# Optimization experiments

Hardware: AMD Instinct MI355X
Metric: run time of the kernel (lower is better)

## Reference

```python
"""One inference step of a hybrid chunk-causal streaming encoder trunk (DEPTH layers).

Each layer is a single mixer sub-layer with parallel head groups (Hymba style):
  h = RMSNorm_pre(x) * (1 + scale(c)) + shift(c)          (adaLN modulation)
  one combined input projection h @ w_in -> columns partitioned into
     stick-breaking group : q, k, v (8 heads x 64) and a SiLU gate (512)
     MLA group            : c_q (384), c_kv (256), shared rotary key (32), SiLU gate (512)
  stick-breaking attention (strictly per-frame causal, no positional encoding)
  multi-head latent attention (block-causal chunk mask, CHUNK = 64, decoupled rotary key)
  branch outputs * SiLU(gate), concatenated -> one output projection w_out
  y = x + gate(c) * RMSNorm_post(out)                   (sandwich norm, adaLN gate)

Inputs:
  x_prompt (BATCH, SEQ, D_MODEL), x_sample (DEC_BATCH, DEC_SEQ, D_MODEL)
  cache_sb_k, cache_sb_v   (DEPTH, DEC_BATCH, PAST_LEN, SB_HEADS, SB_HEAD_DIM)
  cache_mla_ckv            (DEPTH, DEC_BATCH, PAST_LEN, KV_LORA_RANK)   normalised latent
  cache_mla_krope          (DEPTH, DEC_BATCH, PAST_LEN, MLA_ROPE_DIM)   rotated shared key
  c_prompt (BATCH, D_MODEL), c_sample (DEC_BATCH, D_MODEL)
  weights, each with a leading DEPTH axis.
Output tuple:
  (y_prompt (BATCH, SEQ, D_MODEL),
   y_sample (DEC_BATCH, DEC_SEQ, D_MODEL),
   new_sb_k_prompt   (DEPTH, BATCH, SEQ, SB_HEADS, SB_HEAD_DIM),
   new_sb_v_prompt   (DEPTH, BATCH, SEQ, SB_HEADS, SB_HEAD_DIM),
   new_ckv_prompt    (DEPTH, BATCH, SEQ, KV_LORA_RANK),
   new_krope_prompt  (DEPTH, BATCH, SEQ, MLA_ROPE_DIM),
   new_sb_k_sample   (DEPTH, DEC_BATCH, DEC_SEQ, SB_HEADS, SB_HEAD_DIM),
   new_sb_v_sample   (DEPTH, DEC_BATCH, DEC_SEQ, SB_HEADS, SB_HEAD_DIM),
   new_ckv_sample    (DEPTH, DEC_BATCH, DEC_SEQ, KV_LORA_RANK),
   new_krope_sample  (DEPTH, DEC_BATCH, DEC_SEQ, MLA_ROPE_DIM))
"""
import jax, jax.numpy as jnp
from jax import lax

D_MODEL = 1024
BATCH = 32
SEQ = 2048
DEPTH = 1
DEC_BATCH = 16
DEC_SEQ = 64
PAST_LEN = 4096

CHUNK = 64
Q_BLOCK = 128
D_MIX = D_MODEL
SB_WIDTH = D_MIX // 2
MLA_WIDTH = D_MIX - SB_WIDTH
SB_HEAD_DIM = 64
SB_HEADS = SB_WIDTH // SB_HEAD_DIM
MLA_V_DIM = 64
MLA_HEADS = MLA_WIDTH // MLA_V_DIM
MLA_NOPE_DIM = 64
MLA_ROPE_DIM = 32
Q_LORA_RANK = 3 * D_MODEL // 8
KV_LORA_RANK = D_MODEL // 4
ROPE_THETA = 10000.0
EPS = 1e-6
IN_SIZES = (SB_WIDTH, SB_WIDTH, SB_WIDTH, SB_WIDTH,
            Q_LORA_RANK, KV_LORA_RANK, MLA_ROPE_DIM, MLA_WIDTH)
IN_COLS = SB_WIDTH * 4 + Q_LORA_RANK + KV_LORA_RANK + MLA_ROPE_DIM + MLA_WIDTH


def rms_norm(x, g):
    xf = x.astype(jnp.float32)
    y = xf * lax.rsqrt(jnp.mean(xf * xf, axis=-1, keepdims=True) + EPS)
    return (y * g.astype(jnp.float32)).astype(x.dtype)


def rope(x, pos):
    r = x.shape[-1]
    inv_freq = ROPE_THETA ** (-jnp.arange(0, r, 2, dtype=jnp.float32) / r)
    ang = pos.astype(jnp.float32)[:, None] * inv_freq[None, :]
    cos = jnp.cos(ang)[:, None, :]
    sin = jnp.sin(ang)[:, None, :]
    xf = x.astype(jnp.float32)
    x1, x2 = xf[..., : r // 2], xf[..., r // 2:]
    return jnp.concatenate([x1 * cos - x2 * sin, x2 * cos + x1 * sin], axis=-1).astype(x.dtype)


def split_cols(a, sizes):
    out, start = [], 0
    for s in sizes:
        out.append(a[..., start:start + s])
        start += s
    return out


def stick_breaking_block(q, k, v, q_pos, k_pos):
    z = jnp.einsum('bqhd,bkhd->bhqk', q, k).astype(jnp.float32) * (SB_HEAD_DIM ** -0.5)
    causal = k_pos[None, :] < q_pos[:, None]
    log_beta = jax.nn.log_sigmoid(z)
    log_rem = jnp.where(causal, log_beta - z, 0.0)
    tail = lax.cumsum(log_rem, axis=3, reverse=True) - log_rem
    w = jnp.where(causal, jnp.exp(log_beta + tail), 0.0)
    return jnp.einsum('bhqk,bkhd->bqhd', w.astype(v.dtype), v)


def mla_block(q_nope, q_rope, k_nope, k_rope, v, q_pos, k_pos):
    s = (jnp.einsum('bqhn,bkhn->bhqk', q_nope, k_nope)
         + jnp.einsum('bqhr,bkr->bhqk', q_rope, k_rope)).astype(jnp.float32)
    s = s * ((MLA_NOPE_DIM + MLA_ROPE_DIM) ** -0.5)
    visible = (k_pos[None, :] // CHUNK) <= (q_pos[:, None] // CHUNK)
    s = jnp.where(visible, s, jnp.finfo(jnp.float32).min)
    p = jax.nn.softmax(s, axis=-1)
    return jnp.einsum('bhqk,bkhv->bqhv', p.astype(v.dtype), v)


def sweep_query_blocks(fn, qs, kvs, q_pos, k_pos):
    b, t = qs[0].shape[0], qs[0].shape[1]
    if t <= Q_BLOCK:
        return fn(*qs, *kvs, q_pos, k_pos)
    n = t // Q_BLOCK
    qs_b = tuple(jnp.moveaxis(a.reshape(b, n, Q_BLOCK, *a.shape[2:]), 1, 0) for a in qs)

    def one(args):
        blk, pos = args
        return fn(*blk, *kvs, pos, k_pos)

    out = lax.map(one, (qs_b, q_pos.reshape(n, Q_BLOCK)))
    return jnp.moveaxis(out, 0, 1).reshape(b, t, *out.shape[3:])


def mixer_layer(x, c, pos, past_sb_k, past_sb_v, past_ckv, past_krope,
                ada_w, ada_b, pre_g, w_in, q_norm_g, w_uq, kv_norm_g, w_ukv, w_out, post_g):
    b, t, _ = x.shape
    mod = jax.nn.silu(c) @ ada_w + ada_b
    shift, scale, gate = jnp.split(mod[:, None, :], 3, axis=-1)
    h = rms_norm(x, pre_g) * (1.0 + scale) + shift
    proj = h @ w_in
    sb_q, sb_k, sb_v, sb_g, c_q, c_kv, k_rope, mla_g = split_cols(proj, IN_SIZES)
    sb_q = sb_q.reshape(b, t, SB_HEADS, SB_HEAD_DIM)
    sb_k = sb_k.reshape(b, t, SB_HEADS, SB_HEAD_DIM)
    sb_v = sb_v.reshape(b, t, SB_HEADS, SB_HEAD_DIM)
    q = (rms_norm(c_q, q_norm_g) @ w_uq).reshape(b, t, MLA_HEADS, MLA_NOPE_DIM + MLA_ROPE_DIM)
    q_nope = q[..., :MLA_NOPE_DIM]
    q_rope = rope(q[..., MLA_NOPE_DIM:], pos)
    c_kv = rms_norm(c_kv, kv_norm_g)
    k_rope = rope(k_rope[:, :, None, :], pos)[:, :, 0, :]
    if past_sb_k is None:
        all_sb_k, all_sb_v, all_ckv, all_krope, k_pos = sb_k, sb_v, c_kv, k_rope, pos
    else:
        past_len = past_sb_k.shape[1]
        all_sb_k = jnp.concatenate([past_sb_k, sb_k], axis=1)
        all_sb_v = jnp.concatenate([past_sb_v, sb_v], axis=1)
        all_ckv = jnp.concatenate([past_ckv, c_kv], axis=1)
        all_krope = jnp.concatenate([past_krope, k_rope], axis=1)
        k_pos = jnp.concatenate([jnp.arange(past_len, dtype=jnp.int32), pos])
    tk = all_ckv.shape[1]
    kv = (all_ckv @ w_ukv).reshape(b, tk, MLA_HEADS, MLA_NOPE_DIM + MLA_V_DIM)
    k_nope, mla_v = kv[..., :MLA_NOPE_DIM], kv[..., MLA_NOPE_DIM:]
    sb_o = sweep_query_blocks(stick_breaking_block, (sb_q,), (all_sb_k, all_sb_v), pos, k_pos)
    mla_o = sweep_query_blocks(mla_block, (q_nope, q_rope), (k_nope, all_krope, mla_v), pos, k_pos)
    mixed = jnp.concatenate([sb_o.reshape(b, t, SB_WIDTH) * jax.nn.silu(sb_g),
                             mla_o.reshape(b, t, MLA_WIDTH) * jax.nn.silu(mla_g)], axis=-1)
    y = x + gate * rms_norm(mixed @ w_out, post_g)
    return y, sb_k, sb_v, c_kv, k_rope


def setup_inputs(seed: int = 0) -> dict:
    key = jax.random.key(seed)
    ks = jax.random.split(key, 20)
    f32 = jnp.float32
    nrm = lambda k, shape, s=1.0: (jax.random.normal(k, shape, f32) * s)
    return {
        "x_prompt": nrm(ks[0], (BATCH, SEQ, D_MODEL)),
        "x_sample": nrm(ks[1], (DEC_BATCH, DEC_SEQ, D_MODEL)),
        "cache_sb_k": nrm(ks[2], (DEPTH, DEC_BATCH, PAST_LEN, SB_HEADS, SB_HEAD_DIM)),
        "cache_sb_v": nrm(ks[3], (DEPTH, DEC_BATCH, PAST_LEN, SB_HEADS, SB_HEAD_DIM)),
        "cache_mla_ckv": nrm(ks[4], (DEPTH, DEC_BATCH, PAST_LEN, KV_LORA_RANK)),
        "cache_mla_krope": nrm(ks[5], (DEPTH, DEC_BATCH, PAST_LEN, MLA_ROPE_DIM)),
        "c_prompt": nrm(ks[6], (BATCH, D_MODEL)),
        "c_sample": nrm(ks[7], (DEC_BATCH, D_MODEL)),
        "ada_w": nrm(ks[8], (DEPTH, D_MODEL, 3 * D_MODEL), D_MODEL ** -0.5),
        "ada_b": nrm(ks[9], (DEPTH, 3 * D_MODEL), 0.01),
        "pre_norm_g": 1.0 + nrm(ks[10], (DEPTH, D_MODEL), 0.01),
        "w_in": nrm(ks[11], (DEPTH, D_MODEL, IN_COLS), D_MODEL ** -0.5),
        "q_norm_g": 1.0 + nrm(ks[12], (DEPTH, Q_LORA_RANK), 0.01),
        "w_uq": nrm(ks[13], (DEPTH, Q_LORA_RANK, MLA_HEADS * (MLA_NOPE_DIM + MLA_ROPE_DIM)), Q_LORA_RANK ** -0.5),
        "kv_norm_g": 1.0 + nrm(ks[14], (DEPTH, KV_LORA_RANK), 0.01),
        "w_ukv": nrm(ks[15], (DEPTH, KV_LORA_RANK, MLA_HEADS * (MLA_NOPE_DIM + MLA_V_DIM)), KV_LORA_RANK ** -0.5),
        "w_out": nrm(ks[16], (DEPTH, D_MIX, D_MODEL), D_MIX ** -0.5),
        "post_norm_g": 1.0 + nrm(ks[17], (DEPTH, D_MODEL), 0.01),
    }


def reference(x_prompt, x_sample, cache_sb_k, cache_sb_v, cache_mla_ckv, cache_mla_krope,
              c_prompt, c_sample, ada_w, ada_b, pre_norm_g, w_in, q_norm_g, w_uq,
              kv_norm_g, w_ukv, w_out, post_norm_g):
    pos_p = jnp.arange(x_prompt.shape[1], dtype=jnp.int32)
    pos_s = cache_sb_k.shape[2] + jnp.arange(x_sample.shape[1], dtype=jnp.int32)
    yp, ys = x_prompt, x_sample
    sk_p, sv_p, ckv_p, kr_p = [], [], [], []
    sk_s, sv_s, ckv_s, kr_s = [], [], [], []
    for l in range(DEPTH):
        w = (ada_w[l], ada_b[l], pre_norm_g[l], w_in[l], q_norm_g[l], w_uq[l],
             kv_norm_g[l], w_ukv[l], w_out[l], post_norm_g[l])
        yp, a, b_, c_, d_ = mixer_layer(yp, c_prompt, pos_p, None, None, None, None, *w)
        sk_p.append(a); sv_p.append(b_); ckv_p.append(c_); kr_p.append(d_)
        ys, a, b_, c_, d_ = mixer_layer(ys, c_sample, pos_s, cache_sb_k[l], cache_sb_v[l],
                                        cache_mla_ckv[l], cache_mla_krope[l], *w)
        sk_s.append(a); sv_s.append(b_); ckv_s.append(c_); kr_s.append(d_)
    return (yp, ys,
            jnp.stack(sk_p), jnp.stack(sv_p), jnp.stack(ckv_p), jnp.stack(kr_p),
            jnp.stack(sk_s), jnp.stack(sv_s), jnp.stack(ckv_s), jnp.stack(kr_s))
```

## Files before the change

### kernel.hip

```cpp
#include <hip/hip_runtime.h>
#include <hip/hip_cooperative_groups.h>
#include <cstdio>
namespace cg = cooperative_groups;

#define DI __device__ __forceinline__
typedef unsigned short u16;
typedef short bf16x8 __attribute__((ext_vector_type(8)));
typedef short s16x4 __attribute__((ext_vector_type(4)));
typedef float f32x4 __attribute__((ext_vector_type(4)));
typedef float f32x16 __attribute__((ext_vector_type(16)));
typedef unsigned u32x4 __attribute__((ext_vector_type(4)));
typedef unsigned u32x2 __attribute__((ext_vector_type(2)));

constexpr int T_P = 2048, T_S = 64, PAST = 4096;
constexpr int NTOK_P = 65536, NTOK = 66560;
constexpr int TKS = PAST + T_S;
constexpr int NKV = NTOK_P + 16 * TKS;
constexpr int IN_COLS = 3232, NPAD = 3328;
constexpr float EPS = 1e-6f;
constexpr float LOG2E = 1.4426950408889634f;
constexpr float QS_SB = 0.125f * LOG2E;
constexpr float QS_MLA = 0.10206207261596575f * LOG2E;
constexpr float SB_DONE = -170.f;

constexpr size_t O_YP = 0, O_YS = 67108864, O_SKP = 68157440, O_SVP = 101711872, O_CKVP = 135266304, O_KRP = 152043520,
                 O_SKS = 154140672, O_SVS = 154664960, O_CKVS = 155189248, O_KRS = 155451392;

constexpr size_t OFF_CTR = 0;
constexpr size_t OFF_MOD = 256;
constexpr size_t OFF_ROPE = OFF_MOD + 589824;
constexpr size_t OFF_WIN = OFF_ROPE + 270336;
constexpr size_t OFF_WUQ = OFF_WIN + 6815744;
constexpr size_t OFF_WUKV = OFF_WUQ + 589824;
constexpr size_t OFF_WOUT = OFF_WUKV + 524288;
constexpr size_t OFF_CQSS = OFF_WOUT + 2097152;
constexpr size_t OFF_ROWSS = OFF_CQSS + 532480;
constexpr size_t OFF_H = OFF_ROWSS + 1064960;
constexpr size_t OFF_GATES = OFF_H + 136314880;
constexpr size_t OFF_SBQ = OFF_GATES + 136314880;
constexpr size_t OFF_SBK = OFF_SBQ + 68157440;
constexpr size_t OFF_SBV = OFF_SBK + 68157440;
constexpr size_t OFF_CQ = OFF_SBV + 68157440;
constexpr size_t OFF_CKV = OFF_CQ + 51118080;
constexpr size_t OFF_KROPE = OFF_CKV + 67633152;
constexpr size_t OFF_QMLA = OFF_KROPE + 8454144;
constexpr size_t OFF_KV = OFF_QMLA + 102236160;
constexpr size_t WS_END = OFF_KV + 270532608;

constexpr int LDS_BYTES = 131072 + 4096;

struct P {
  const float *x_prompt, *x_sample, *cache_sb_k, *cache_sb_v, *cache_ckv, *cache_krope, *c_prompt, *c_sample,
      *ada_w, *ada_b, *pre_g, *w_in, *q_norm_g, *w_uq, *kv_norm_g, *w_ukv, *w_out, *post_g;
  float* out;
  char* ws;
};

DI unsigned pk2(float a, float b) {
  typedef __bf16 bf2 __attribute__((ext_vector_type(2)));
  typedef float f2 __attribute__((ext_vector_type(2)));
  f2 v = {a, b};
  bf2 r = __builtin_convertvector(v, bf2);
  return __builtin_bit_cast(unsigned, r);
}
DI u16 bf1(float a) { return (u16)(pk2(a, 0.f) & 0xffffu); }
DI float bflo(unsigned v) { return __uint_as_float(v << 16); }
DI float bfhi(unsigned v) { return __uint_as_float(v & 0xffff0000u); }
DI float silu_f(float x) { return x / (1.f + __expf(-x)); }
DI float ex2(float x) { return __builtin_amdgcn_exp2f(x); }
DI float lg2(float x) { return __builtin_amdgcn_logf(x); }
DI float wave_sum(float v) {
#pragma unroll
  for (int o = 1; o < 64; o <<= 1) v += __shfl_xor(v, o);
  return v;
}
#define MFMA32(a, b, c) __builtin_amdgcn_mfma_f32_32x32x16_bf16((a), (b), (c), 0, 0, 0)
#define MFMA16(a, b, c) __builtin_amdgcn_mfma_f32_16x16x32_bf16((a), (b), (c), 0, 0, 0)

typedef __attribute__((address_space(3))) s16x4* lds_s16x4_ptr;
DI s16x4 tr_read(const char* ptr) {
  return __builtin_amdgcn_ds_read_tr16_b64_v4i16((lds_s16x4_ptr)(unsigned)(size_t)ptr);
}

DI int win_src_col(int p) {
  if (p < 2432) return p;
  if (p < 2464) return 2688 + (p - 2432);
  if (p < 2560) return -1;
  if (p < 2816) return 2432 + (p - 2560);
  return 2720 + (p - 2816);
}

DI void transpose_w(const float* __restrict__ W, int K, int N, int NP, u16* __restrict__ Wt, const float* __restrict__ kscale,
                    bool perm, int gtid, int gstride) {
  const int nk8 = K / 8;
  for (int e = gtid; e < NP * nk8; e += gstride) {
    const int pcol = e % NP, k8 = e / NP;
    const int c = perm ? win_src_col(pcol) : pcol;
    float v[8];
#pragma unroll
    for (int i = 0; i < 8; ++i) {
      float x = (c >= 0) ? W[(size_t)(k8 * 8 + i) * N + c] : 0.f;
      if (kscale) x *= kscale[k8 * 8 + i];
      v[i] = x;
    }
    u32x4 o = {pk2(v[0], v[1]), pk2(v[2], v[3]), pk2(v[4], v[5]), pk2(v[6], v[7])};
    *(u32x4*)(Wt + (size_t)pcol * K + k8 * 8) = o;
  }
}

DI void mod_job(const P& p, int job, float* lds) {
  const int cc = job % 48, bh = job / 48;
  const int tid = threadIdx.x, lane = tid & 63, w = tid >> 6;
  float* mod = (float*)(p.ws + OFF_MOD);
  __syncthreads();
  for (int e = tid; e < 24 * 1024; e += 512) {
    const int bl = e >> 10, k = e & 1023;
    const int b = bh * 24 + bl;
    const float cv = b < 32 ? p.c_prompt[b * 1024 + k] : p.c_sample[(b - 32) * 1024 + k];
    lds[k * 24 + bl] = silu_f(cv);
  }
  __syncthreads();
  float acc[24];
#pragma unroll
  for (int i = 0; i < 24; ++i) acc[i] = 0.f;
  const int col = cc * 64 + lane;
  for (int k = w * 128; k < w * 128 + 128; ++k) {
    const float wv = p.ada_w[(size_t)k * 3072 + col];
    const f32x4* s4 = (const f32x4*)(lds + k * 24);
#pragma unroll
    for (int q = 0; q < 6; ++q) {
      const f32x4 s = s4[q];
      acc[q * 4 + 0] += s.x * wv; acc[q * 4 + 1] += s.y * wv; acc[q * 4 + 2] += s.z * wv; acc[q * 4 + 3] += s.w * wv;
    }
  }
  __syncthreads();
#pragma unroll
  for (int i = 0; i < 24; ++i) lds[(w * 24 + i) * 64 + lane] = acc[i];
  __syncthreads();
  for (int e = tid; e < 24 * 64; e += 512) {
    const int bl = e >> 6, l = e & 63;
    float s = 0.f;
#pragma unroll
    for (int ww = 0; ww < 8; ++ww) s += lds[(ww * 24 + bl) * 64 + l];
    const int b = bh * 24 + bl, c = cc * 64 + l;
    mod[b * 3072 + c] = s + p.ada_b[c];
  }
  __syncthreads();
}

DI void phase0(const P& p, char* smem) {
  const int tid = threadIdx.x;
  const int gtid = blockIdx.x * 512 + tid, gstride = gridDim.x * 512;
  if (gtid == 0) { *(int*)(p.ws + OFF_CTR) = 0; }
  for (int job = blockIdx.x; job < 96; job += gridDim.x) mod_job(p, job, (float*)smem);
  transpose_w(p.w_in, 1024, IN_COLS, NPAD, (u16*)(p.ws + OFF_WIN), nullptr, true, gtid, gstride);
  transpose_w(p.w_uq, 384, 768, 768, (u16*)(p.ws + OFF_WUQ), p.q_norm_g, false, gtid, gstride);
  transpose_w(p.w_ukv, 256, 1024, 1024, (u16*)(p.ws + OFF_WUKV), nullptr, false, gtid, gstride);
  transpose_w(p.w_out, 1024, 1024, 1024, (u16*)(p.ws + OFF_WOUT), nullptr, false, gtid, gstride);
  {
    u16* ckv = (u16*)(p.ws + OFF_CKV);
    for (int e = gtid; e < 16 * PAST * 32; e += gstride) {
      const int c8 = e & 31, s = (e >> 5) & 4095, b = e >> 17;
      const f32x4* src = (const f32x4*)(p.cache_ckv + ((size_t)(b * PAST + s) * 256 + c8 * 8));
      const f32x4 a = src[0], c = src[1];
      u32x4 o = {pk2(a.x, a.y), pk2(a.z, a.w), pk2(c.x, c.y), pk2(c.z, c.w)};
      *(u32x4*)(ckv + ((size_t)(NTOK + b * PAST + s) * 256 + c8 * 8)) = o;
    }
    u16* kr = (u16*)(p.ws + OFF_KROPE);
    for (int e = gtid; e < 16 * PAST * 4; e += gstride) {
      const int c8 = e & 3, s = (e >> 2) & 4095, b = e >> 14;
      const f32x4* src = (const f32x4*)(p.cache_krope + ((size_t)(b * PAST + s) * 32 + c8 * 8));
      const f32x4 a = src[0], c = src[1];
      u32x4 o = {pk2(a.x, a.y), pk2(a.z, a.w), pk2(c.x, c.y), pk2(c.z, c.w)};
      *(u32x4*)(kr + ((size_t)(NTOK + b * PAST + s) * 32 + c8 * 8)) = o;
    }
  }
// ... 257 lines not shown
            const int row = row0 + ai * 128 + m * 16, rl = rl0 + ai * 128 + m * 16;
            const int ridx = samp ? 2048 + (rl & 63) : (rl & 2047);
            f32x4 o[2];
#pragma unroll
            for (int n = 0; n < 2; ++n) {
              const f32x4 cs = *(const f32x4*)(tab + ridx * 32 + i0 + 4 * n), sn = *(const f32x4*)(tab + ridx * 32 + 16 + i0 + 4 * n);
              const f32x4 mine = acc[ai][1][m][n];
              f32x4 oth; oth.x = __shfl_xor(mine.x, 32); oth.y = __shfl_xor(mine.y, 32); oth.z = __shfl_xor(mine.z, 32); oth.w = __shfl_xor(mine.w, 32);
              o[n] = (fq < 2) ? (mine * cs - oth * sn) : (mine * cs + oth * sn);
            }
            *(f32x4*)(okr + (size_t)rl * 32 + 8 * fq) = o[0]; *(f32x4*)(okr + (size_t)rl * 32 + 8 * fq + 4) = o[1];
            *(u32x4*)(kr + (size_t)row * 32 + 8 * fq) = pack8(o[0], o[1]);
          }
      }
    } else {
      float ss[2][4];
#pragma unroll
      for (int ai = 0; ai < 2; ++ai)
#pragma unroll
        for (int m = 0; m < 4; ++m) ss[ai][m] = (sq4(acc[ai][0][m][0]) + sq4(acc[ai][0][m][1])) + (sq4(acc[ai][1][m][0]) + sq4(acc[ai][1][m][1]));
      rowsum_xch(ss, (LAS float*)(lds + XCH_OFF), wr, wc, fr, fq);
      float* ofb = out_ + (samp ? O_CKVS : O_CKVP) + c8;
      u16* base = (u16*)(ws_ + OFF_CKV) + c8;
      f32x4 gv[2][2];
#pragma unroll
      for (int bj = 0; bj < 2; ++bj)
#pragma unroll
        for (int n = 0; n < 2; ++n) gv[bj][n] = *(const f32x4*)(p.kv_norm_g + bj * 128 + c8 + 4 * n);
#pragma unroll
      for (int ai = 0; ai < 2; ++ai)
#pragma unroll
        for (int m = 0; m < 4; ++m) {
          const float r = rsqrtf(ss[ai][m] * (1.f / 256.f) + EPS);
          float* of = ofb + (size_t)(rl0 + ai * 128 + m * 16) * 256; u16* rp = base + (size_t)(row0 + ai * 128 + m * 16) * 256;
#pragma unroll
          for (int bj = 0; bj < 2; ++bj) {
            const f32x4 a = acc[ai][bj][m][0] * r * gv[bj][0], b = acc[ai][bj][m][1] * r * gv[bj][1];
            *(f32x4*)(of + bj * 128) = a; *(f32x4*)(of + bj * 128 + 4) = b;
            *(u32x4*)(rp + bj * 128) = pack8(a, b);
          }
        }
    }
  }
};

struct EpiG2 {
  static constexpr bool PERM = false;
  P p;
  DI void operator()(const acc_t& acc, const Unit& u, int, int, int, int) const {
    int t_ = threadIdx.x; asm volatile("" : "+v"(t_));
    const int wid_ = __builtin_amdgcn_readfirstlane(t_ >> 6), wr = wid_ >> 2, wc = wid_ & 3, fr = t_ & 15, fq = (t_ >> 4) & 3;
    char* ws_ = p.ws; float* out_ = p.out; asm volatile("" : "+s"(ws_), "+s"(out_));
    (void)out_;
    const bool samp = u.pm >= 256;
    const int row0 = u.pm * 256 + wr * 64 + fr;
    const float* cqss = (const float*)(ws_ + OFF_CQSS);
    const float* tab = (const float*)(ws_ + OFF_ROPE);
    u16* dst = (u16*)(ws_ + OFF_QMLA);
#pragma unroll
    for (int ai = 0; ai < 2; ++ai)
#pragma unroll
      for (int m = 0; m < 4; ++m) {
        const int row = row0 + ai * 128 + m * 16;
        const float r = rsqrtf((cqss[row] + cqss[NTOK + row]) * (1.f / 384.f) + EPS) * QS_MLA;
        const int ridx = samp ? 2048 + ((row - NTOK_P) & 63) : (row & 2047);
#pragma unroll
        for (int bj = 0; bj < 2; ++bj) {
          const int gi = u.pn * 8 + bj * 4 + wc;
          f32x4 x1 = acc[ai][bj][m][0] * r, x2 = acc[ai][bj][m][1] * r;
          if (gi % 3 == 2) {
            const f32x4 cs = *(const f32x4*)(tab + ridx * 32 + 4 * fq), sn = *(const f32x4*)(tab + ridx * 32 + 16 + 4 * fq);
            const f32x4 o1 = x1 * cs - x2 * sn, o2 = x2 * cs + x1 * sn;
            x1 = o1; x2 = o2;
          }
          u16* rp = dst + (size_t)row * 768 + gi * 32 + 4 * fq;
          *(u32x2*)(rp) = (u32x2){pk2(x1.x, x1.y), pk2(x1.z, x1.w)};
          *(u32x2*)(rp + 16) = (u32x2){pk2(x2.x, x2.y), pk2(x2.z, x2.w)};
        }
        __builtin_amdgcn_sched_barrier(0);
      }
  }
};

struct EpiG3 {
  static constexpr bool PERM = true;
  P p;
  DI void operator()(const acc_t& acc, const Unit& u, int, int, int, int) const {
    int t_ = threadIdx.x; asm volatile("" : "+v"(t_));
    const int wid_ = __builtin_amdgcn_readfirstlane(t_ >> 6), wr = wid_ >> 2, wc = wid_ & 3, fr = t_ & 15, fq = (t_ >> 4) & 3;
    char* ws_ = p.ws; float* out_ = p.out; asm volatile("" : "+s"(ws_), "+s"(out_));
    (void)out_;
    u16* base = (u16*)(ws_ + OFF_KV) + u.pn * 256 + wc * 32 + 8 * fq;
    const int row0 = u.pm * 256 + wr * 64 + fr;
#pragma unroll
    for (int ai = 0; ai < 2; ++ai)
#pragma unroll
      for (int m = 0; m < 4; ++m) { u16* rp = base + (size_t)(row0 + ai * 128 + m * 16) * 1024;
#pragma unroll
        for (int bj = 0; bj < 2; ++bj) *(u32x4*)(rp + bj * 128) = pack8(acc[ai][bj][m][0], acc[ai][bj][m][1]); }
  }
};

struct EpiG4 {
  static constexpr bool PERM = true;
  P p; LAS unsigned char* lds;
  DI void operator()(const acc_t& acc, const Unit& u, int, int, int, int) const {
    int t_ = threadIdx.x; asm volatile("" : "+v"(t_));
    const int wid_ = __builtin_amdgcn_readfirstlane(t_ >> 6), wr = wid_ >> 2, wc = wid_ & 3, fr = t_ & 15, fq = (t_ >> 4) & 3;
    char* ws_ = p.ws; float* out_ = p.out; asm volatile("" : "+s"(ws_), "+s"(out_));
    (void)out_;
    const int row0 = u.pm * 256 + wr * 64 + fr;
    float ss[2][4];
#pragma unroll
    for (int ai = 0; ai < 2; ++ai)
#pragma unroll
      for (int m = 0; m < 4; ++m) ss[ai][m] = (sq4(acc[ai][0][m][0]) + sq4(acc[ai][0][m][1])) + (sq4(acc[ai][1][m][0]) + sq4(acc[ai][1][m][1]));
    rowsum_xch(ss, (LAS float*)(lds + XCH_OFF), wr, wc, fr, fq);
    float* rss = (float*)(ws_ + OFF_ROWSS) + (size_t)u.pn * NTOK;
    if (wc == 0 && fq == 0) {
#pragma unroll
      for (int ai = 0; ai < 2; ++ai)
#pragma unroll
        for (int m = 0; m < 4; ++m) rss[row0 + ai * 128 + m * 16] = ss[ai][m];
    }
    u16* base = (u16*)(ws_ + OFF_GATES) + u.pn * 256 + wc * 32 + 8 * fq;
#pragma unroll
    for (int ai = 0; ai < 2; ++ai)
#pragma unroll
      for (int m = 0; m < 4; ++m) { u16* rp = base + (size_t)(row0 + ai * 128 + m * 16) * 1024;
#pragma unroll
        for (int bj = 0; bj < 2; ++bj) *(u32x4*)(rp + bj * 128) = pack8(acc[ai][bj][m][0], acc[ai][bj][m][1]); }
  }
};

DI void gemm_g1(const P& p, char* smem) {
  StaticOrder S; S.init(NTOK, NPAD, gridDim.x, blockIdx.x);
  EpiG1 E{p, (LAS unsigned char*)smem};
  gemm_phase((LAS unsigned char*)smem, (const u16*)(p.ws + OFF_H), (const u16*)(p.ws + OFF_WIN), 1024, S, E);
}
DI void gemm_g23(const P& p, char* smem) {
  { StaticOrder S; S.init(NTOK, 768, gridDim.x, blockIdx.x);
    EpiG2 E{p};
    gemm_phase((LAS unsigned char*)smem, (const u16*)(p.ws + OFF_CQ), (const u16*)(p.ws + OFF_WUQ), 384, S, E); }
  { StaticOrder S; S.init(NKV, 1024, gridDim.x, (blockIdx.x + 128) % gridDim.x);
    EpiG3 E{p};
    gemm_phase((LAS unsigned char*)smem, (const u16*)(p.ws + OFF_CKV), (const u16*)(p.ws + OFF_WUKV), 256, S, E); }
}
DI void gemm_g4(const P& p, char* smem) {
  StaticOrder S; S.init(NTOK, 1024, gridDim.x, blockIdx.x);
  EpiG4 E{p, (LAS unsigned char*)smem};
  gemm_phase((LAS unsigned char*)smem, (const u16*)(p.ws + OFF_H), (const u16*)(p.ws + OFF_WOUT), 1024, S, E);
}

constexpr int KS_SB = 144, KS_MLA = 208, VS = 144;
constexpr int MLA_STAGE = 64 * KS_MLA + 64 * VS;
constexpr int SB_STAGE = 64 * KS_SB + 64 * VS;
constexpr int FLAG_OFF = 49152;

DI void pv_step(const char* Vt, const bf16x8 (&pb)[4], f32x16 (&o)[2], int lane) {
  const int lh = lane >> 5, q4 = (lane & 15) >> 2, p4 = lane & 3, g1 = (lane >> 4) & 1;
  const char* vb = Vt + (4 * lh + q4) * VS + 32 * g1 + 8 * p4;
#pragma unroll
  for (int ks = 0; ks < 4; ++ks) {
#pragma unroll
    for (int dvt = 0; dvt < 2; ++dvt) {
      const s16x4 lo = tr_read(vb + (ks * 16) * VS + dvt * 64);
      const s16x4 hi = tr_read(vb + (ks * 16 + 8) * VS + dvt * 64);
      const bf16x8 vf = __builtin_shufflevector(lo, hi, 0, 1, 2, 3, 4, 5, 6, 7);
      o[dvt] = MFMA32(vf, pb[ks], o[dvt]);
    }
  }
}

DI void pack_p(const f32x16 (&s)[2], bf16x8 (&pb)[4]) {
#pragma unroll
  for (int mt = 0; mt < 2; ++mt)
#pragma unroll
    for (int h = 0; h < 2; ++h) {
      u32x4 t = {pk2(s[mt][8 * h + 0], s[mt][8 * h + 1]), pk2(s[mt][8 * h + 2], s[mt][8 * h + 3]),
                 pk2(s[mt][8 * h + 4], s[mt][8 * h + 5]), pk2(s[mt][8 * h + 6], s[mt][8 * h + 7])};
      pb[mt * 2 + h] = __builtin_bit_cast(bf16x8, t);
    }
}

DI void store_o(const P& p, const f32x16 (&o)[2], float inv, size_t tok, int colbase, int lh) {
  const u16* gates = (const u16*)(p.ws + OFF_GATES);
  u16* mixed = (u16*)(p.ws + OFF_H);
#pragma unroll
  for (int dvt = 0; dvt < 2; ++dvt)
#pragma unroll
    for (int g = 0; g < 4; ++g) {
      const size_t off = tok * 1024 + colbase + dvt * 32 + g * 8 + lh * 4;
      const u32x2 gt = *(const u32x2*)(gates + off);
      u32x2 ov = {pk2(o[dvt][4 * g + 0] * inv * bflo(gt.x), o[dvt][4 * g + 1] * inv * bfhi(gt.x)),
                  pk2(o[dvt][4 * g + 2] * inv * bflo(gt.y), o[dvt][4 * g + 3] * inv * bfhi(gt.y))};
      *(u32x2*)(mixed + off) = ov;
    }
}

DI void mla_item(const P& p, char* smem, int b, int hd, int q0, bool samp) {
  const int tid = threadIdx.x, w = tid >> 6, lane = tid & 63, l32 = lane & 31, lh = lane >> 5;
  const int nq = samp ? 64 : 256;
  const bool active = (w * 32 < nq);
  const int qw0 = q0 + w * 32;
  const size_t tokrow0 = samp ? (size_t)(NTOK_P + b * 64) : (size_t)b * 2048;
  const int nkb_blk = samp ? 65 : (q0 / 64 + 4);
  const int nkb_w = samp ? 65 : (qw0 / 64 + 1);
  const u16* kv = (const u16*)(p.ws + OFF_KV);
  const u16* krope = (const u16*)(p.ws + OFF_KROPE);
  bf16x8 qf[6];
  if (active) {
    const u16* qp = (const u16*)(p.ws + OFF_QMLA) + (tokrow0 + qw0 + l32) * 768 + hd * 96 + lh * 8;
#pragma unroll
    for (int ks = 0; ks < 6; ++ks) qf[ks] = *(const bf16x8*)(qp + ks * 16);
  } else {
#pragma unroll
    for (int ks = 0; ks < 6; ++ks) qf[ks] = (bf16x8){0, 0, 0, 0, 0, 0, 0, 0};
  }
  u32x4 rkn, rvv, rkr;
  rkr = (u32x4){0, 0, 0, 0};
  auto gload = [&](int kb) {
    const size_t trow0 = samp ? (kb < 64 ? (size_t)(NTOK + b * PAST + kb * 64) : (size_t)(NTOK_P + b * 64)) : (size_t)(b * 2048 + kb * 64);
    const size_t row = trow0 + (tid >> 3);
    const u16* base = kv + row * 1024 + hd * 128 + (tid & 7) * 8;
    rkn = *(const u32x4*)base;
    rvv = *(const u32x4*)(base + 64);
    if (tid < 256) rkr = *(const u32x4*)(krope + (trow0 + (tid >> 2)) * 32 + (tid & 3) * 8);
  };
  auto lstore = [&](int buf) {
    char* Kt = smem + buf * MLA_STAGE; char* Vt = Kt + 64 * KS_MLA;
    *(u32x4*)(Kt + (tid >> 3) * KS_MLA + (tid & 7) * 16) = rkn;
    *(u32x4*)(Vt + (tid >> 3) * VS + (tid & 7) * 16) = rvv;
    if (tid < 256) *(u32x4*)(Kt + (tid >> 2) * KS_MLA + 128 + (tid & 3) * 16) = rkr;
  };
  f32x16 o[2];
#pragma unroll
  for (int i = 0; i < 16; ++i) { o[0][i] = 0.f; o[1][i] = 0.f; }
  float mrun = -1e30f, lsum = 0.f;
  gload(0); lstore(0);
  __syncthreads();
  for (int kb = 0; kb < nkb_blk; ++kb) {
    const bool has_next = kb + 1 < nkb_blk;
    if (has_next) gload(kb + 1);
    if (active && kb < nkb_w) {
      const char* Kt = smem + (kb & 1) * MLA_STAGE; const char* Vt = Kt + 64 * KS_MLA;
      f32x16 s[2];
#pragma unroll
      for (int i = 0; i < 16; ++i) { s[0][i] = 0.f; s[1][i] = 0.f; }
      const char* kp = Kt + l32 * KS_MLA + lh * 16;
#pragma unroll
      for (int ks = 0; ks < 6; ++ks) {
        const bf16x8 a0 = *(const bf16x8*)(kp + ks * 32);
        const bf16x8 a1 = *(const bf16x8*)(kp + 32 * KS_MLA + ks * 32);
        s[0] = MFMA32(a0, qf[ks], s[0]);
        s[1] = MFMA32(a1, qf[ks], s[1]);
      }
      float mx = s[0][0];
#pragma unroll
      for (int i = 1; i < 16; ++i) mx = fmaxf(mx, s[0][i]);
#pragma unroll
      for (int i = 0; i < 16; ++i) mx = fmaxf(mx, s[1][i]);
      mx = fmaxf(mx, __shfl_xor(mx, 32));
      const float mn = fmaxf(mrun, mx);
      const float alpha = ex2(mrun - mn);
      mrun = mn;
      float ps = 0.f;
#pragma unroll
      for (int i = 0; i < 16; ++i) { s[0][i] = ex2(s[0][i] - mn); s[1][i] = ex2(s[1][i] - mn); ps += s[0][i] + s[1][i]; }
      lsum = lsum * alpha + ps;
#pragma unroll
      for (int i = 0; i < 16; ++i) { o[0][i] *= alpha; o[1][i] *= alpha; }
      bf16x8 pb[4];
      pack_p(s, pb);
      pv_step(Vt, pb, o, lane);
    }
    if (has_next) lstore((kb + 1) & 1);
    __syncthreads();
  }
  if (active) {
    const float lt = lsum + __shfl_xor(lsum, 32);
    store_o(p, o, 1.f / lt, tokrow0 + qw0 + l32, 512 + hd * 64, lh);
  }
}

DI void sb_item(const P& p, char* smem, int b, int hd, int q0, bool samp) {
  const int tid = threadIdx.x, w = tid >> 6, lane = tid & 63, l32 = lane & 31, lh = lane >> 5;
  const int nq = samp ? 64 : 256;
  const bool active = (w * 32 < nq);
  const int qw0 = q0 + w * 32;
  const int qpos_w0 = samp ? PAST + qw0 : qw0;
  const size_t tokrow0 = samp ? (size_t)(NTOK_P + b * 64) : (size_t)b * 2048;
  const int kb_hi = samp ? 64 : (q0 / 64 + 3);
  const u16* sbk = (const u16*)(p.ws + OFF_SBK);
  const u16* sbv = (const u16*)(p.ws + OFF_SBV);
  int* flags = (int*)(smem + FLAG_OFF);
  bf16x8 qf[4];
  if (active) {
    const u16* qp = (const u16*)(p.ws + OFF_SBQ) + (tokrow0 + qw0 + l32) * 512 + hd * 64 + lh * 8;
#pragma unroll
    for (int ks = 0; ks < 4; ++ks) qf[ks] = *(const bf16x8*)(qp + ks * 16);
  } else {
#pragma unroll
    for (int ks = 0; ks < 4; ++ks) qf[ks] = (bf16x8){0, 0, 0, 0, 0, 0, 0, 0};
  }
  f32x4 fk0, fk1, fv0, fv1;
  fk0 = fk1 = fv0 = fv1 = (f32x4){0.f, 0.f, 0.f, 0.f};
  auto gload = [&](int kb) {
    const int r = tid >> 3, c = tid & 7;
    if (samp && kb < 64) {
      const size_t off = ((size_t)(b * PAST + kb * 64 + r) * 8 + hd) * 64 + c * 8;
      const f32x4* ks = (const f32x4*)(p.cache_sb_k + off);
      const f32x4* vs = (const f32x4*)(p.cache_sb_v + off);
      fk0 = ks[0]; fk1 = ks[1]; fv0 = vs[0]; fv1 = vs[1];
    } else {
      const size_t row = samp ? (size_t)(NTOK_P + b * 64 + r) : (size_t)b * 2048 + (size_t)kb * 64 + r;
      fk0 = *(const f32x4*)(sbk + row * 512 + hd * 64 + c * 8);
      fv0 = *(const f32x4*)(sbv + row * 512 + hd * 64 + c * 8);
    }
  };
  auto lstore = [&](int buf, int kb) {
    char* Kt = smem + buf * SB_STAGE; char* Vt = Kt + 64 * KS_SB;
    const int r = tid >> 3, c = tid & 7;
    if (samp && kb < 64) {
      u32x4 k = {pk2(fk0.x, fk0.y), pk2(fk0.z, fk0.w), pk2(fk1.x, fk1.y), pk2(fk1.z, fk1.w)};
      u32x4 v = {pk2(fv0.x, fv0.y), pk2(fv0.z, fv0.w), pk2(fv1.x, fv1.y), pk2(fv1.z, fv1.w)};
      *(u32x4*)(Kt + r * KS_SB + c * 16) = k;
      *(u32x4*)(Vt + r * VS + c * 16) = v;
    } else {
      *(f32x4*)(Kt + r * KS_SB + c * 16) = fk0;
      *(f32x4*)(Vt + r * VS + c * 16) = fv0;
    }
  };
  f32x16 o[2];
#pragma unroll
  for (int i = 0; i < 16; ++i) { o[0][i] = 0.f; o[1][i] = 0.f; }
  float T = 0.f;
  bool done = false;
  gload(kb_hi); lstore(0, kb_hi);
  __syncthreads();
  int kb = kb_hi, it = 0;
  for (;;) {
    const bool has_next = kb > 0;
    if (has_next) gload(kb - 1);
    if (active && !done && (kb * 64 <= qpos_w0 + 30)) {
      const char* Kt = smem + (it & 1) * SB_STAGE; const char* Vt = Kt + 64 * KS_SB;
      f32x16 s[2];
#pragma unroll
      for (int i = 0; i < 16; ++i) { s[0][i] = 0.f; s[1][i] = 0.f; }
      const char* kp = Kt + l32 * KS_SB + lh * 16;
#pragma unroll
      for (int ks = 0; ks < 4; ++ks) {
        const bf16x8 a0 = *(const bf16x8*)(kp + ks * 32);
        const bf16x8 a1 = *(const bf16x8*)(kp + 32 * KS_SB + ks * 32);
        s[0] = MFMA32(a0, qf[ks], s[0]);
        s[1] = MFMA32(a1, qf[ks], s[1]);
      }
      const int qpos = qpos_w0 + l32;
      const int kt0 = kb * 64 + lh * 4;
      const bool diag = (kb * 64 + 63 >= qpos_w0);
      f32x16 lr[2];
#pragma unroll
      for (int mt = 0; mt < 2; ++mt)
#pragma unroll
        for (int i = 0; i < 16; ++i) {
          const float z = s[mt][i];
          const float e = ex2(-fabsf(z));
          const float lp = lg2(1.f + e);
          float lbv = fminf(z, 0.f) - lp;
          float lrv = fminf(-z, 0.f) - lp;
          if (diag) {
            const bool c = (kt0 + mt * 32 + (i >> 2) * 8 + (i & 3)) < qpos;
            lbv = c ? lbv : -1e30f;
            lrv = c ? lrv : 0.f;
          }
          s[mt][i] = lbv; lr[mt][i] = lrv;
        }
      float R[8], Ro[8];
#pragma unroll
      for (int k8 = 0; k8 < 8; ++k8) {
        const int mt = k8 >> 2, g = k8 & 3;
        R[k8] = (lr[mt][4 * g] + lr[mt][4 * g + 1]) + (lr[mt][4 * g + 2] + lr[mt][4 * g + 3]);
      }
#pragma unroll
      for (int k8 = 0; k8 < 8; ++k8) Ro[k8] = __shfl_xor(R[k8], 32);
      float Pg = T;
#pragma unroll
      for (int k8 = 7; k8 >= 0; --k8) {
        const int mt = k8 >> 2, g = k8 & 3;
        const float t3 = Pg + (lh == 0 ? Ro[k8] : 0.f);
        const float t2 = t3 + lr[mt][4 * g + 3];
        const float t1 = t2 + lr[mt][4 * g + 2];
        const float t0 = t1 + lr[mt][4 * g + 1];
        s[mt][4 * g + 3] = ex2(s[mt][4 * g + 3] + t3);
        s[mt][4 * g + 2] = ex2(s[mt][4 * g + 2] + t2);
        s[mt][4 * g + 1] = ex2(s[mt][4 * g + 1] + t1);
        s[mt][4 * g + 0] = ex2(s[mt][4 * g + 0] + t0);
        Pg += R[k8] + Ro[k8];
      }
      T = Pg;
      bf16x8 pb[4];
      pack_p(s, pb);
      pv_step(Vt, pb, o, lane);
      done = (__builtin_amdgcn_ballot_w64(T < SB_DONE) == ~0ull);
    }
    if (lane == 0) flags[(it & 1) * 8 + w] = (!active || done) ? 1 : 0;
    if (has_next) lstore((it + 1) & 1, kb - 1);
    __syncthreads();
    if (!has_next) break;
    int alld = 1;
#pragma unroll
    for (int i = 0; i < 8; ++i) alld &= flags[(it & 1) * 8 + i];
    if (alld) break;
    --kb; ++it;
  }
  if (active) store_o(p, o, 1.f, tokrow0 + qw0 + l32, hd * 64, lh);
}

DI void attn_phase(const P& p, char* smem) {
  __shared__ int s_item;
  int* ctr = (int*)(p.ws + OFF_CTR);
  constexpr int N_MS = 128, N_SS = 128, N_MP = 2048, N_SP = 2048;
  for (;;) {
    __syncthreads();
    if (threadIdx.x == 0) s_item = atomicAdd(ctr, 1);
    __syncthreads();
    int item = s_item;
    if (item >= N_MS + N_SS + N_MP + N_SP) break;
    if (item < N_MS) { mla_item(p, smem, item >> 3, item & 7, 0, true); continue; }
    item -= N_MS;
    if (item < N_SS) { sb_item(p, smem, item >> 3, item & 7, 0, true); continue; }
    item -= N_SS;
    if (item < N_MP) { const int qt = 7 - (item >> 8), bh = item & 255; mla_item(p, smem, bh >> 3, bh & 7, qt * 256, false); continue; }
    item -= N_MP;
    { const int qt = 7 - (item >> 8), bh = item & 255; sb_item(p, smem, bh >> 3, bh & 7, qt * 256, false); }
  }
}

DI void phase_fin(const P& p) {
  const int lane = threadIdx.x & 63, gw = blockIdx.x * 8 + (threadIdx.x >> 6), ngw = gridDim.x * 8;
  const float* mod = (const float*)(p.ws + OFF_MOD);
  const float* rss = (const float*)(p.ws + OFF_ROWSS);
  const u16* outp = (const u16*)(p.ws + OFF_GATES);
  for (int row = gw; row < NTOK; row += ngw) {
    const float* xr; int bm;
    if (row < NTOK_P) { xr = p.x_prompt + (size_t)row * 1024; bm = row >> 11; }
    else { xr = p.x_sample + (size_t)(row - NTOK_P) * 1024; bm = 32 + ((row - NTOK_P) >> 6); }
    const float ss = (rss[row] + rss[NTOK + row]) + (rss[2 * NTOK + row] + rss[3 * NTOK + row]);
    const float r = rsqrtf(ss * (1.f / 1024.f) + EPS);
    const f32x4* x4 = (const f32x4*)xr;
    const f32x4* gt4 = (const f32x4*)(mod + bm * 3072 + 2048);
    const f32x4* pg4 = (const f32x4*)p.post_g;
    const u32x2* o2 = (const u32x2*)(outp + (size_t)row * 1024);
    f32x4* y4 = (f32x4*)(p.out + (size_t)row * 1024);
#pragma unroll
    for (int j = 0; j < 4; ++j) {
      const int c4 = lane + 64 * j;
      const f32x4 x = x4[c4], gt = gt4[c4], pg = pg4[c4];
      const u32x2 ov = o2[c4];
      f32x4 y;
      y.x = x.x + gt.x * (bflo(ov.x) * r * pg.x);
      y.y = x.y + gt.y * (bfhi(ov.x) * r * pg.y);
      y.z = x.z + gt.z * (bflo(ov.y) * r * pg.z);
      y.w = x.w + gt.w * (bfhi(ov.y) * r * pg.w);
      y4[c4] = y;
    }
  }
}

__global__ void __launch_bounds__(512) sbmla_fwd(P p, int ph_lo, int ph_hi) {
  extern __shared__ __attribute__((aligned(16))) char smem[];
  cg::grid_group grid = cg::this_grid();
#define PHASE(i, call) if (ph_lo <= (i) && (i) < ph_hi) { call; if ((i) + 1 < ph_hi) grid.sync(); }
  PHASE(0, phase0(p, smem))
  PHASE(1, phase1(p))
  PHASE(2, gemm_g1(p, smem))
  PHASE(3, gemm_g23(p, smem))
  PHASE(4, attn_phase(p, smem))
  PHASE(5, gemm_g4(p, smem))
  PHASE(6, phase_fin(p))
#undef PHASE
}

#ifndef N_LAUNCH_SPLIT
#define N_LAUNCH_SPLIT 0
#endif

extern "C" void kernel_launch(void* const* d_in, const int* in_sizes, int n_in, void* d_out, int out_size, void* d_ws, size_t ws_size,
                              hipStream_t stream) {
  static int grid_blocks = 0;
  if (grid_blocks == 0) {
    if (n_in != 18 || ws_size < WS_END) { fprintf(stderr, "kernel_launch: unexpected n_in %d or ws_size %zu (need %zu)\n", n_in, ws_size, (size_t)WS_END); grid_blocks = -1; return; }
    int dev = 0, cus = 0, per_cu = 0;
    hipGetDevice(&dev);
    hipDeviceGetAttribute(&cus, hipDeviceAttributeMultiprocessorCount, dev);
    if (hipFuncSetAttribute((const void*)sbmla_fwd, hipFuncAttributeMaxDynamicSharedMemorySize, LDS_BYTES) != hipSuccess)
      fprintf(stderr, "kernel_launch: hipFuncSetAttribute failed\n");
    if (hipOccupancyMaxActiveBlocksPerMultiprocessor(&per_cu, (const void*)sbmla_fwd, 512, LDS_BYTES) != hipSuccess || per_cu < 1) {
      fprintf(stderr, "kernel_launch: occupancy query gave %d\n", per_cu); per_cu = 1;
    }
    (void)hipGetLastError();
    grid_blocks = cus * per_cu;
    if (grid_blocks > 256) grid_blocks = 256;
    fprintf(stderr, "kernel_launch: grid %d (cus %d per_cu %d)\n", grid_blocks, cus, per_cu);
  }
  if (grid_blocks < 0) return;
  P p{};
  const float** pp = (const float**)&p;
  for (int i = 0; i < 18; ++i) pp[i] = (const float*)d_in[i];
  p.out = (float*)d_out;
  p.ws = (char*)d_ws;
#if N_LAUNCH_SPLIT
  for (int ph = 0; ph < 7; ++ph) {
    int lo = ph, hi = ph + 1;
    hipLaunchKernelGGL(sbmla_fwd, dim3(grid_blocks), dim3(512), LDS_BYTES, stream, p, lo, hi);
  }
#else
  int lo = 0, hi = 7;
  void* args[] = {&p, &lo, &hi};
  hipError_t e = hipLaunchCooperativeKernel((const void*)sbmla_fwd, dim3(grid_blocks), dim3(512), args, LDS_BYTES, stream);
  if (e != hipSuccess) fprintf(stderr, "cooperative launch failed: %s (grid %d)\n", hipGetErrorString(e), grid_blocks);
#endif
}
```

Before: 1.876 ms.

## Rework stick-breaking attention into linear-domain products with diagonal-block preloading

Stick-breaking attention now works in the probability domain. It uses a sigmoid via rcp and running products of (1-beta), replacing the log-space softplus, lg2 and per-element ex2. The early-exit threshold moves from a log value to a product value. The SB item preloads all diagonal KV blocks into a 6-stage LDS ring, so each warp can start at its own diagonal block instead of the block-wide high block. MLA online softmax skips the alpha rescale when no lane's max grows, wave indices are made scalar with readfirstlane, and V stride and LDS layout grow. This trades more LDS use, which may lower occupancy, and less float headroom in the products for fewer transcendentals and less wasted masked work. A REP_PHASE debug macro is also added but is off by default.

```diff
diff --git a/kernel.hip b/kernel.hip
--- a/kernel.hip
+++ b/kernel.hip
@@ -21,7 +21,7 @@
 constexpr float LOG2E = 1.4426950408889634f;
 constexpr float QS_SB = 0.125f * LOG2E;
 constexpr float QS_MLA = 0.10206207261596575f * LOG2E;
-constexpr float SB_DONE = -170.f;
+constexpr float SB_DONE = 7.5e-37f;
 
 constexpr size_t O_YP = 0, O_YS = 67108864, O_SKP = 68157440, O_SVP = 101711872, O_CKVP = 135266304, O_KRP = 152043520,
                  O_SKS = 154140672, O_SVS = 154664960, O_CKVS = 155189248, O_KRS = 155451392;
@@ -585,10 +585,10 @@
   gemm_phase((LAS unsigned char*)smem, (const u16*)(p.ws + OFF_H), (const u16*)(p.ws + OFF_WOUT), 1024, S, E);
 }
 
-constexpr int KS_SB = 144, KS_MLA = 208, VS = 144;
+constexpr int KS_SB = 144, KS_MLA = 208, VS = 192;
 constexpr int MLA_STAGE = 64 * KS_MLA + 64 * VS;
 constexpr int SB_STAGE = 64 * KS_SB + 64 * VS;
-constexpr int FLAG_OFF = 49152;
+constexpr int FLAG_OFF = 65536;
 
 DI void pv_step(const char* Vt, const bf16x8 (&pb)[4], f32x16 (&o)[2], int lane) {
   const int lh = lane >> 5, q4 = (lane & 15) >> 2, p4 = lane & 3, g1 = (lane >> 4) & 1;
@@ -632,7 +632,8 @@
 }
 
 DI void mla_item(const P& p, char* smem, int b, int hd, int q0, bool samp) {
-  const int tid = threadIdx.x, w = tid >> 6, lane = tid & 63, l32 = lane & 31, lh = lane >> 5;
+  int tid = threadIdx.x; asm volatile("" : "+v"(tid));
+  const int w = __builtin_amdgcn_readfirstlane(tid >> 6), lane = tid & 63, l32 = lane & 31, lh = lane >> 5;
   const int nq = samp ? 64 : 256;
   const bool active = (w * 32 < nq);
   const int qw0 = q0 + w * 32;
@@ -695,14 +696,17 @@
       for (int i = 0; i < 16; ++i) mx = fmaxf(mx, s[1][i]);
       mx = fmaxf(mx, __shfl_xor(mx, 32));
       const float mn = fmaxf(mrun, mx);
-      const float alpha = ex2(mrun - mn);
+      if (__builtin_amdgcn_ballot_w64(mn > mrun) != 0ull) {
+        const float alpha = ex2(mrun - mn);
+        lsum *= alpha;
+#pragma unroll
+        for (int i = 0; i < 16; ++i) { o[0][i] *= alpha; o[1][i] *= alpha; }
+      }
       mrun = mn;
-      float ps = 0.f;
-#pragma unroll
-      for (int i = 0; i < 16; ++i) { s[0][i] = ex2(s[0][i] - mn); s[1][i] = ex2(s[1][i] - mn); ps += s[0][i] + s[1][i]; }
-      lsum = lsum * alpha + ps;
-#pragma unroll
-      for (int i = 0; i < 16; ++i) { o[0][i] *= alpha; o[1][i] *= alpha; }
+      float ps0 = 0.f, ps1 = 0.f;
+#pragma unroll
+      for (int i = 0; i < 16; ++i) { s[0][i] = ex2(s[0][i] - mn); s[1][i] = ex2(s[1][i] - mn); ps0 += s[0][i]; ps1 += s[1][i]; }
+      lsum += ps0 + ps1;
       bf16x8 pb[4];
       pack_p(s, pb);
       pv_step(Vt, pb, o, lane);
@@ -716,17 +720,20 @@
   }
 }
 
+constexpr int SB_NS = 6;
 DI void sb_item(const P& p, char* smem, int b, int hd, int q0, bool samp) {
-  const int tid = threadIdx.x, w = tid >> 6, lane = tid & 63, l32 = lane & 31, lh = lane >> 5;
+  int tid = threadIdx.x; asm volatile("" : "+v"(tid));
+  const int w = __builtin_amdgcn_readfirstlane(tid >> 6), lane = tid & 63, l32 = lane & 31, lh = lane >> 5;
   const int nq = samp ? 64 : 256;
   const bool active = (w * 32 < nq);
   const int qw0 = q0 + w * 32;
   const int qpos_w0 = samp ? PAST + qw0 : qw0;
   const size_t tokrow0 = samp ? (size_t)(NTOK_P + b * 64) : (size_t)b * 2048;
-  const int kb_hi = samp ? 64 : (q0 / 64 + 3);
+  const int dw = samp ? 64 : (q0 >> 6) + (w >> 1);
+  const int d_min = samp ? 64 : (q0 >> 6), d_cnt = samp ? 1 : 4;
   const u16* sbk = (const u16*)(p.ws + OFF_SBK);
   const u16* sbv = (const u16*)(p.ws + OFF_SBV);
-  int* flags = (int*)(smem + FLAG_OFF);
+  int* flags = (int*)(smem + SB_NS * SB_STAGE);
   bf16x8 qf[4];
   if (active) {
     const u16* qp = (const u16*)(p.ws + OFF_SBQ) + (tokrow0 + qw0 + l32) * 512 + hd * 64 + lh * 8;
@@ -736,25 +743,43 @@
 #pragma unroll
     for (int ks = 0; ks < 4; ++ks) qf[ks] = (bf16x8){0, 0, 0, 0, 0, 0, 0, 0};
   }
+  const int r = tid >> 3, c = tid & 7;
+  {
+    f32x4 pk[4], pv[4];
+#pragma unroll
+    for (int i = 0; i < 4; ++i) {
+      if (i < d_cnt) {
+        const size_t row = samp ? (size_t)(NTOK_P + b * 64 + r) : (size_t)b * 2048 + (size_t)(d_min + i) * 64 + r;
+        pk[i] = *(const f32x4*)(sbk + row * 512 + hd * 64 + c * 8);
+        pv[i] = *(const f32x4*)(sbv + row * 512 + hd * 64 + c * 8);
+      }
+    }
+#pragma unroll
+    for (int i = 0; i < 4; ++i) {
+      if (i < d_cnt) {
+        char* Kt = smem + ((d_min + i) % SB_NS) * SB_STAGE; char* Vt = Kt + 64 * KS_SB;
+        *(f32x4*)(Kt + r * KS_SB + c * 16) = pk[i];
+        *(f32x4*)(Vt + r * VS + c * 16) = pv[i];
+      }
+    }
+  }
   f32x4 fk0, fk1, fv0, fv1;
   fk0 = fk1 = fv0 = fv1 = (f32x4){0.f, 0.f, 0.f, 0.f};
   auto gload = [&](int kb) {
-    const int r = tid >> 3, c = tid & 7;
-    if (samp && kb < 64) {
+    if (samp) {
       const size_t off = ((size_t)(b * PAST + kb * 64 + r) * 8 + hd) * 64 + c * 8;
       const f32x4* ks = (const f32x4*)(p.cache_sb_k + off);
       const f32x4* vs = (const f32x4*)(p.cache_sb_v + off);
       fk0 = ks[0]; fk1 = ks[1]; fv0 = vs[0]; fv1 = vs[1];
     } else {
-      const size_t row = samp ? (size_t)(NTOK_P + b * 64 + r) : (size_t)b * 2048 + (size_t)kb * 64 + r;
+      const size_t row = (size_t)b * 2048 + (size_t)kb * 64 + r;
       fk0 = *(const f32x4*)(sbk + row * 512 + hd * 64 + c * 8);
       fv0 = *(const f32x4*)(sbv + row * 512 + hd * 64 + c * 8);
     }
   };
-  auto lstore = [&](int buf, int kb) {
-    char* Kt = smem + buf * SB_STAGE; char* Vt = Kt + 64 * KS_SB;
-    const int r = tid >> 3, c = tid & 7;
-    if (samp && kb < 64) {
+  auto lstore = [&](int kb) {
+    char* Kt = smem + (kb % SB_NS) * SB_STAGE; char* Vt = Kt + 64 * KS_SB;
+    if (samp) {
       u32x4 k = {pk2(fk0.x, fk0.y), pk2(fk0.z, fk0.w), pk2(fk1.x, fk1.y), pk2(fk1.z, fk1.w)};
       u32x4 v = {pk2(fv0.x, fv0.y), pk2(fv0.z, fv0.w), pk2(fv1.x, fv1.y), pk2(fv1.z, fv1.w)};
       *(u32x4*)(Kt + r * KS_SB + c * 16) = k;
@@ -767,16 +792,16 @@
   f32x16 o[2];
 #pragma unroll
   for (int i = 0; i < 16; ++i) { o[0][i] = 0.f; o[1][i] = 0.f; }
-  float T = 0.f;
+  float Pg = 1.f;
   bool done = false;
-  gload(kb_hi); lstore(0, kb_hi);
   __syncthreads();
-  int kb = kb_hi, it = 0;
-  for (;;) {
-    const bool has_next = kb > 0;
-    if (has_next) gload(kb - 1);
-    if (active && !done && (kb * 64 <= qpos_w0 + 30)) {
-      const char* Kt = smem + (it & 1) * SB_STAGE; const char* Vt = Kt + 64 * KS_SB;
+  for (int t = 0;; ++t) {
+    const int kbn = d_min - (t + 1);
+    const bool has_next = kbn >= 0;
+    if (has_next) gload(kbn);
+    const int kbw = dw - t;
+    if (active && !done && kbw >= 0) {
+      const char* Kt = smem + (kbw % SB_NS) * SB_STAGE; const char* Vt = Kt + 64 * KS_SB;
       f32x16 s[2];
 #pragma unroll
       for (int i = 0; i < 16; ++i) { s[0][i] = 0.f; s[1][i] = 0.f; }
@@ -789,62 +814,57 @@
         s[1] = MFMA32(a1, qf[ks], s[1]);
       }
       const int qpos = qpos_w0 + l32;
-      const int kt0 = kb * 64 + lh * 4;
-      const bool diag = (kb * 64 + 63 >= qpos_w0);
-      f32x16 lr[2];
+      const int kt0 = kbw * 64 + lh * 4;
+      const bool diag = (kbw * 64 + 63 >= qpos_w0);
+      f32x16 om[2];
 #pragma unroll
       for (int mt = 0; mt < 2; ++mt)
 #pragma unroll
         for (int i = 0; i < 16; ++i) {
-          const float z = s[mt][i];
-          const float e = ex2(-fabsf(z));
-          const float lp = lg2(1.f + e);
-          float lbv = fminf(z, 0.f) - lp;
-          float lrv = fminf(-z, 0.f) - lp;
+          const float z = __builtin_amdgcn_fmed3f(s[mt][i], -126.f, 126.f);
+          const float e = ex2(-z);
+          float bt = __builtin_amdgcn_rcpf(1.f + e);
+          float omv = e * bt;
           if (diag) {
-            const bool c = (kt0 + mt * 32 + (i >> 2) * 8 + (i & 3)) < qpos;
-            lbv = c ? lbv : -1e30f;
-            lrv = c ? lrv : 0.f;
+            const bool cz = (kt0 + mt * 32 + (i >> 2) * 8 + (i & 3)) < qpos;
+            bt = cz ? bt : 0.f;
+            omv = cz ? omv : 1.f;
           }
-          s[mt][i] = lbv; lr[mt][i] = lrv;
+          s[mt][i] = bt; om[mt][i] = omv;
         }
       float R[8], Ro[8];
 #pragma unroll
       for (int k8 = 0; k8 < 8; ++k8) {
         const int mt = k8 >> 2, g = k8 & 3;
-        R[k8] = (lr[mt][4 * g] + lr[mt][4 * g + 1]) + (lr[mt][4 * g + 2] + lr[mt][4 * g + 3]);
+        R[k8] = (om[mt][4 * g] * om[mt][4 * g + 1]) * (om[mt][4 * g + 2] * om[mt][4 * g + 3]);
       }
 #pragma unroll
       for (int k8 = 0; k8 < 8; ++k8) Ro[k8] = __shfl_xor(R[k8], 32);
-      float Pg = T;
 #pragma unroll
       for (int k8 = 7; k8 >= 0; --k8) {
         const int mt = k8 >> 2, g = k8 & 3;
-        const float t3 = Pg + (lh == 0 ? Ro[k8] : 0.f);
-        const float t2 = t3 + lr[mt][4 * g + 3];
-        const float t1 = t2 + lr[mt][4 * g + 2];
-        const float t0 = t1 + lr[mt][4 * g + 1];
-        s[mt][4 * g + 3] = ex2(s[mt][4 * g + 3] + t3);
-        s[mt][4 * g + 2] = ex2(s[mt][4 * g + 2] + t2);
-        s[mt][4 * g + 1] = ex2(s[mt][4 * g + 1] + t1);
-        s[mt][4 * g + 0] = ex2(s[mt][4 * g + 0] + t0);
-        Pg += R[k8] + Ro[k8];
+        const float t3 = lh == 0 ? Pg * Ro[k8] : Pg;
+        const float t2 = t3 * om[mt][4 * g + 3];
+        const float t1 = t2 * om[mt][4 * g + 2];
+        const float t0 = t1 * om[mt][4 * g + 1];
+        s[mt][4 * g + 3] *= t3;
+        s[mt][4 * g + 2] *= t2;
+        s[mt][4 * g + 1] *= t1;
+        s[mt][4 * g + 0] *= t0;
+        Pg *= R[k8] * Ro[k8];
       }
-      T = Pg;
       bf16x8 pb[4];
       pack_p(s, pb);
       pv_step(Vt, pb, o, lane);
-      done = (__builtin_amdgcn_ballot_w64(T < SB_DONE) == ~0ull);
-    }
-    if (lane == 0) flags[(it & 1) * 8 + w] = (!active || done) ? 1 : 0;
-    if (has_next) lstore((it + 1) & 1, kb - 1);
+      done = (__builtin_amdgcn_ballot_w64(Pg < SB_DONE) == ~0ull);
+    }
+    if (lane == 0) flags[(t & 1) * 8 + w] = (!active || done || kbw < 1) ? 1 : 0;
+    if (has_next) lstore(kbn);
     __syncthreads();
-    if (!has_next) break;
     int alld = 1;
 #pragma unroll
-    for (int i = 0; i < 8; ++i) alld &= flags[(it & 1) * 8 + i];
+    for (int i = 0; i < 8; ++i) alld &= flags[(t & 1) * 8 + i];
     if (alld) break;
-    --kb; ++it;
   }
   if (active) store_o(p, o, 1.f, tokrow0 + qw0 + l32, hd * 64, lh);
 }
@@ -903,7 +923,12 @@
 __global__ void __launch_bounds__(512) sbmla_fwd(P p, int ph_lo, int ph_hi) {
   extern __shared__ __attribute__((aligned(16))) char smem[];
   cg::grid_group grid = cg::this_grid();
-#define PHASE(i, call) if (ph_lo <= (i) && (i) < ph_hi) { call; if ((i) + 1 < ph_hi) grid.sync(); }
+#ifndef REP_PHASE
+#define REP_PHASE -1
+#endif
+#define PHASE(i, call) if (ph_lo <= (i) && (i) < ph_hi) { call; \
+    if (REP_PHASE == (i)) { grid.sync(); if ((i) == 4) { if (blockIdx.x == 0 && threadIdx.x == 0) *(int*)(p.ws + OFF_CTR) = 0; grid.sync(); } call; } \
+    if ((i) + 1 < ph_hi) grid.sync(); }
   PHASE(0, phase0(p, smem))
   PHASE(1, phase1(p))
   PHASE(2, gemm_g1(p, smem))
```

After: 1.797 ms. 1.04x faster.
